# Performance work log

Measured on AMD Instinct MI355X. Metric: run time of the kernel, lower is better.

Reference implementation:

```python
"""Chunk-causal hybrid streaming-encoder trunk, YOCO-style dual path.

Layers 0..N_A-1 (mixer A): causal width-4 depthwise conv + RG-LRU recurrence (Griffin recurrent block).
After the last A layer (including its channel mixer) one shared K/V is projected from the residual stream.
Layers N_A..DEPTH-1 (mixer B): differential attention (Diff-Transformer) over that shared K/V with a
block-causal chunk mask (CHUNK frames), NoPE, own query projection per layer.
Every layer: half-step SwiGLU -> token mixer -> half-step SwiGLU (macaron). Every sub-layer is
sandwich-RMSNormed (pre and post) and adaLN-modulated (shift, scale, gate) by the per-sequence vector c.

Inputs: x (BATCH, SEQ, D_MODEL) float32, c (BATCH, D_MODEL) float32, plus weights.
Output: (BATCH, SEQ, D_MODEL).
"""
import math
import jax, jax.numpy as jnp
from jax import lax

D_MODEL = 2048
BATCH = 2
SEQ = 4096
DEPTH = 2

CHUNK = 64
N_A = DEPTH // 2
N_B = DEPTH - N_A
N_SUB = 3
D_FF = 3 * D_MODEL
D_RNN = D_MODEL
LRU_BLOCK = 256
LRU_HEADS = D_RNN // LRU_BLOCK
CONV_WIDTH = 4
LRU_C = 8.0
N_HEADS = 8
HEAD_DIM = D_MODEL // (2 * N_HEADS)
V_DIM = 2 * HEAD_DIM
Q_BLOCK = 128
NORM_EPS = 1e-6


def rmsnorm(x, g):
    xf = x.astype(jnp.float32)
    y = xf * lax.rsqrt(jnp.mean(xf * xf, axis=-1, keepdims=True) + NORM_EPS)
    return (y * g.astype(jnp.float32)).astype(x.dtype)


def swiglu(h, w_in, w_out):
    g, u = jnp.split(h @ w_in, 2, axis=-1)
    return (jax.nn.silu(g) * u) @ w_out


def modulated_sublayer(x, fn, g_pre, g_post, mod_j, weight):
    shift = mod_j[:, None, 0]
    scale = mod_j[:, None, 1]
    gate = mod_j[:, None, 2]
    h = rmsnorm(x, g_pre) * (1.0 + scale) + shift
    return x + weight * gate * rmsnorm(fn(h), g_post)


def causal_depthwise_conv(x, w, b):
    S = x.shape[1]
    xp = jnp.pad(x, ((0, 0), (CONV_WIDTH - 1, 0), (0, 0)))
    y = b
    for k in range(CONV_WIDTH):
        y = y + xp[:, k:k + S] * w[k]
    return y


def rglru(x, w_a, b_a, w_x, b_x, lam):
    B, S, C = x.shape
    xb = x.reshape(B, S, LRU_HEADS, LRU_BLOCK)
    r = jax.nn.sigmoid(jnp.einsum('bshi,hij->bshj', xb, w_a).reshape(B, S, C) + b_a)
    i = jax.nn.sigmoid(jnp.einsum('bshi,hij->bshj', xb, w_x).reshape(B, S, C) + b_x)
    log_a = -LRU_C * r.astype(jnp.float32) * jax.nn.softplus(-lam.astype(jnp.float32))
    a = jnp.exp(log_a)
    u = jnp.sqrt(-jnp.expm1(2.0 * log_a)) * (i * x).astype(jnp.float32)

    def combine(left, right):
        a_l, h_l = left
        a_r, h_r = right
        return a_l * a_r, a_r * h_l + h_r

    _, h = lax.associative_scan(combine, (a, u), axis=1)
    return h.astype(x.dtype)


def recurrent_mixer(h, w_in, conv_w, conv_b, w_a, b_a, w_x, b_x, lam, w_out):
    y, xr = jnp.split(h @ w_in, 2, axis=-1)
    xr = causal_depthwise_conv(xr, conv_w, conv_b)
    xr = rglru(xr, w_a, b_a, w_x, b_x, lam)
    return (jax.nn.gelu(y) * xr) @ w_out


def shared_kv(x, c_act, g_kv, w_kv_mod, b_kv_mod, w_kv):
    B, S, _ = x.shape
    shift, scale = jnp.split(c_act @ w_kv_mod + b_kv_mod, 2, axis=-1)
    h = rmsnorm(x, g_kv) * (1.0 + scale[:, None]) + shift[:, None]
    k, v = jnp.split(h @ w_kv, 2, axis=-1)
    return (k.reshape(B, S, N_HEADS, 2, HEAD_DIM), v.reshape(B, S, N_HEADS, V_DIM))


def diff_attention(h, k, v, w_q, lam_qk, g_sub, w_o, lam_init):
    B, S, _ = h.shape
    q = (h @ w_q).reshape(B, S, N_HEADS, 2, HEAD_DIM)
    lq = lam_qk.astype(jnp.float32)
    lam = jnp.exp(jnp.sum(lq[0] * lq[1])) - jnp.exp(jnp.sum(lq[2] * lq[3])) + lam_init
    key_chunk = jnp.arange(S) // CHUNK
    scale = HEAD_DIM ** -0.5
    vf = v.astype(jnp.float32)

    def block(i):
        q0 = i * Q_BLOCK
        qb = lax.dynamic_slice_in_dim(q, q0, Q_BLOCK, axis=1)
        s = jnp.einsum('bqhcd,bkhcd->bhcqk', qb, k).astype(jnp.float32) * scale
        q_chunk = (q0 + jnp.arange(Q_BLOCK)) // CHUNK
        mask = key_chunk[None, :] <= q_chunk[:, None]
        p = jax.nn.softmax(jnp.where(mask, s, -jnp.inf), axis=-1)
        attn = p[:, :, 0] - lam * p[:, :, 1]
        return jnp.einsum('bhqk,bkhe->bqhe', attn, vf)

    o = lax.map(block, jnp.arange(S // Q_BLOCK))
    o = jnp.moveaxis(o, 0, 1).reshape(B, S, N_HEADS, V_DIM)
    o = rmsnorm(o, g_sub) * (1.0 - lam_init)
    return o.reshape(B, S, N_HEADS * V_DIM).astype(h.dtype) @ w_o


def setup_inputs(seed: int = 0) -> dict:
    key = jax.random.key(seed)
    ks = iter(jax.random.split(key, 32))
    f32 = jnp.float32
    D = D_MODEL

    def nrm(shape, std):
        return jax.random.normal(next(ks), shape, f32) * std

    u = jax.random.uniform(next(ks), (N_A, D_RNN), f32, 0.9, 0.999)
    a0 = u ** (1.0 / LRU_C)
    lru_lambda = jnp.log(a0) - jnp.log1p(-a0)
    return {
        'x': nrm((BATCH, SEQ, D), 1.0),
        'c': nrm((BATCH, D), 1.0),
        'w_mod': nrm((DEPTH, D, 3 * N_SUB * D), 0.5 * D ** -0.5),
        'b_mod': nrm((DEPTH, 3 * N_SUB * D), 0.02),
        'norm_gain': 1.0 + nrm((DEPTH, 2 * N_SUB, D), 0.02),
        'w_ffn_in': nrm((DEPTH, 2, D, 2 * D_FF), D ** -0.5),
        'w_ffn_out': nrm((DEPTH, 2, D_FF, D), D_FF ** -0.5),
        'lru_w_in': nrm((N_A, D, 2 * D_RNN), D ** -0.5),
        'lru_conv_w': nrm((N_A, CONV_WIDTH, D_RNN), CONV_WIDTH ** -0.5),
        'lru_conv_b': nrm((N_A, D_RNN), 0.02),
        'lru_w_a': nrm((N_A, LRU_HEADS, LRU_BLOCK, LRU_BLOCK), LRU_BLOCK ** -0.5),
        'lru_b_a': nrm((N_A, D_RNN), 0.02),
        'lru_w_x': nrm((N_A, LRU_HEADS, LRU_BLOCK, LRU_BLOCK), LRU_BLOCK ** -0.5),
        'lru_b_x': nrm((N_A, D_RNN), 0.02),
        'lru_lambda': lru_lambda,
        'lru_w_out': nrm((N_A, D_RNN, D), D_RNN ** -0.5),
        'kv_gain': 1.0 + nrm((D,), 0.02),
        'kv_w_mod': nrm((D, 2 * D), 0.5 * D ** -0.5),
        'kv_b_mod': nrm((2 * D,), 0.02),
        'w_kv': nrm((D, N_HEADS * 2 * HEAD_DIM + N_HEADS * V_DIM), D ** -0.5),
        'attn_w_q': nrm((N_B, D, N_HEADS * 2 * HEAD_DIM), D ** -0.5),
        'attn_lambda_qk': nrm((N_B, 4, HEAD_DIM), 0.1),
        'attn_sub_gain': 1.0 + nrm((N_B, V_DIM), 0.02),
        'attn_w_o': nrm((N_B, N_HEADS * V_DIM, D), (N_HEADS * V_DIM) ** -0.5),
    }


def reference(x, c, w_mod, b_mod, norm_gain, w_ffn_in, w_ffn_out,
              lru_w_in, lru_conv_w, lru_conv_b, lru_w_a, lru_b_a, lru_w_x, lru_b_x,
              lru_lambda, lru_w_out, kv_gain, kv_w_mod, kv_b_mod, w_kv,
              attn_w_q, attn_lambda_qk, attn_sub_gain, attn_w_o):
    B = x.shape[0]
    c_act = jax.nn.silu(c)
    k = None
    v = None
    for l in range(DEPTH):
        if l == N_A:
            k, v = shared_kv(x, c_act, kv_gain, kv_w_mod, kv_b_mod, w_kv)
        mod = (c_act @ w_mod[l] + b_mod[l]).reshape(B, N_SUB, 3, D_MODEL)
        g = norm_gain[l]
        x = modulated_sublayer(x, lambda h: swiglu(h, w_ffn_in[l, 0], w_ffn_out[l, 0]),
                               g[0], g[1], mod[:, 0], 0.5)
        if l < N_A:
            j = l
            mixer = lambda h: recurrent_mixer(h, lru_w_in[j], lru_conv_w[j], lru_conv_b[j],
                                              lru_w_a[j], lru_b_a[j], lru_w_x[j], lru_b_x[j],
                                              lru_lambda[j], lru_w_out[j])
        else:
            j = l - N_A
            lam_init = 0.8 - 0.6 * math.exp(-0.3 * l)
            mixer = lambda h: diff_attention(h, k, v, attn_w_q[j], attn_lambda_qk[j],
                                             attn_sub_gain[j], attn_w_o[j], lam_init)
        x = modulated_sublayer(x, mixer, g[2], g[3], mod[:, 1], 1.0)
        x = modulated_sublayer(x, lambda h: swiglu(h, w_ffn_in[l, 1], w_ffn_out[l, 1]),
                               g[4], g[5], mod[:, 2], 0.5)
    return x
```

## Files before the change

kernel.hip:

```cpp
#include <hip/hip_runtime.h>
#include <hip/hip_bf16.h>
#include <cstdio>
#include <cstdint>
#define MK_PER_PHASE 0
constexpr int NWAVES = 8;
constexpr int NPH = 21;
#ifndef MK_PER_PHASE
#define MK_PER_PHASE 0
#endif
#ifndef MK_STOP_AFTER
#define MK_STOP_AFTER (NPH - 1)
#endif

constexpr int BATCH = 2, SEQ = 4096, DM = 2048, M = BATCH * SEQ, DFF = 6144, NMOD = 18432, NMODT = 2 * NMOD + 4096;
constexpr int NH = 8, VD = 256, LRUB = 256;
constexpr float NORM_EPS = 1e-6f;
constexpr float LAM_INIT = 0.35550906759096315f;

constexpr size_t MiB = 1u << 20;
constexpr size_t WS_CTL = 0, CTL_ZERO_BYTES = 1 * MiB;
constexpr size_t WS_MODP = 2 * MiB, WS_MOD = 8 * MiB, WS_AGP = 9 * MiB, WS_AGH = 11 * MiB, WS_SAGP = 13 * MiB, WS_SAGH = 14 * MiB, WS_GC = 15 * MiB;
constexpr size_t WS_WG = 16 * MiB, WS_WLIN = 18 * MiB, WS_WLOUT = 34 * MiB, WS_WKV = 42 * MiB, WS_WQ = 58 * MiB, WS_WO = 66 * MiB;
constexpr size_t WS_WFIN = 74 * MiB, WS_WFOUT = 266 * MiB;
constexpr size_t WS_XS = 362 * MiB, WS_Y = 426 * MiB, WS_H = 490 * MiB, WS_HKV = 522 * MiB, WS_ACT = 554 * MiB;
// ... 285 lines not shown
                    asm volatile("" : "+v"(acc[ai][0][m][0]), "+v"(acc[ai][0][m][1]), "+v"(acc[ai][1][m][0]), "+v"(acc[ai][1][m][1]));
                    if (m & 1) asm volatile("" ::: "memory"); }
        }
        if (h1 == nullptr && h2 == nullptr) {
#pragma unroll
            for (int ai = 0; ai < 2; ++ai)
#pragma unroll
                for (int m = 0; m < 4; ++m) { const int r = ai * HALF + wr * 64 + m * 16 + fr; const size_t off = (size_t)(u.pm * BM + r) * 2048 + col0;
#pragma unroll
                    for (int bj = 0; bj < 2; ++bj)
#pragma unroll
                        for (int n = 0; n < 2; ++n) *(f32x4*)(xout + off + bj * HALF + n * 16) = acc[ai][bj][m][n]; }
            return;
        }
        st2.run(acc, u, wr, wc, fr, fq, lds, wid, lane);
        typedef unsigned u32x2v __attribute__((ext_vector_type(2)));
        {
            f32x4 cb[2][2], cc[2][2];
#pragma unroll
            for (int bj = 0; bj < 2; ++bj)
#pragma unroll
                for (int n = 0; n < 2; ++n) { cb[bj][n] = *(const f32x4*)(gpre1 + col0 + bj * HALF + n * 16) * (*(const f32x4*)(scale1 + col0 + bj * HALF + n * 16) + 1.0f); cc[bj][n] = *(const f32x4*)(shift1 + col0 + bj * HALF + n * 16); }
#pragma unroll
            for (int ai = 0; ai < 2; ++ai)
#pragma unroll
                for (int m = 0; m < 4; ++m) { const int r = ai * HALF + wr * 64 + m * 16 + fr; const float rs = S[r]; const size_t off = (size_t)(u.pm * BM + r) * 2048 + col0;
#pragma unroll
                    for (int bj = 0; bj < 2; ++bj)
#pragma unroll
                        for (int n = 0; n < 2; ++n) { const f32x4 x1 = acc[ai][bj][m][n]; *(f32x4*)(xout + off + bj * HALF + n * 16) = x1;
                            const f32x4 o = (x1 * rs) * cb[bj][n] + cc[bj][n]; u32x2v w; w.x = cvt_pk_bf16(o[0], o[1]); w.y = cvt_pk_bf16(o[2], o[3]);
                            *(u32x2v*)(h1 + off + bj * HALF + n * 16) = w; }
                    asm volatile("" ::: "memory"); }
        }
        if (h2 != nullptr) {
            f32x4 cb[2][2], cc[2][2];
#pragma unroll
            for (int bj = 0; bj < 2; ++bj)
#pragma unroll
                for (int n = 0; n < 2; ++n) { cb[bj][n] = *(const f32x4*)(gpre2 + col0 + bj * HALF + n * 16) * (*(const f32x4*)(scale2 + col0 + bj * HALF + n * 16) + 1.0f); cc[bj][n] = *(const f32x4*)(shift2 + col0 + bj * HALF + n * 16); }
#pragma unroll
            for (int ai = 0; ai < 2; ++ai)
#pragma unroll
                for (int m = 0; m < 4; ++m) { const int r = ai * HALF + wr * 64 + m * 16 + fr; const float rs = S[r]; const size_t off = (size_t)(u.pm * BM + r) * 2048 + col0;
#pragma unroll
                    for (int bj = 0; bj < 2; ++bj)
#pragma unroll
                        for (int n = 0; n < 2; ++n) { const f32x4 o = (acc[ai][bj][m][n] * rs) * cb[bj][n] + cc[bj][n]; u32x2v w; w.x = cvt_pk_bf16(o[0], o[1]); w.y = cvt_pk_bf16(o[2], o[3]);
                            *(u32x2v*)(h2 + off + bj * HALF + n * 16) = w; }
                    asm volatile("" ::: "memory"); }
        }
    }
};
template <class Epi, class Sched, bool ALIGN_EPI>
__device__ __forceinline__ void gemm_phase(PG8_LAS unsigned char* lds, const Gemm g, const Sched& S, const Epi& E) {
    int tid = threadIdx.x; asm volatile("" : "+v"(tid)); const int wid = __builtin_amdgcn_readfirstlane(tid >> 6), lane = tid & 63, wr = wid >> 2, wc = wid & 3, fr = lane & 15, fq = lane >> 4;
    const int K = g.K, nt = K / BK, lda = g.lda;
    unsigned voffA[2], voffB[2];
#pragma unroll
    for (int i = 0; i < 2; ++i) { int R, C; stage_rc(tid * 16 + i * 8192, R, C); const int Rb = Epi::PERM ? ((R & ~31) + perm32(R & 31)) : R;
        voffA[i] = (unsigned)(R * lda + C) * 2u; voffB[i] = (unsigned)(Rb * BK + C) * 2u; }
    const size_t kstep = (size_t)(BK * 2), kstepB = (size_t)BM * BK * 2;
    const size_t hstepA = (size_t)HALF * lda * 2, hstepB = (size_t)HALF * BK * 2;
    const size_t tstepA = 2 * hstepA, tstepB = (size_t)BM * K * 2;
    const unsigned ldsw = (unsigned)wid * 1024u;
    const int aoff = lds_byte(wr * 64 + fr, fq * 8), boff = lds_byte(wc * 32 + fr, fq * 8);
#define PG8_SA(b, h) (((b) * 2 + (h)) * HTB)
#define PG8_SB(b, h) ((4 + (b) * 2 + (h)) * HTB)
#define PG8_STAGE(bufoff, gbase, voff) do { _Pragma("unroll") for (int _i = 0; _i < 2; ++_i) \
        __builtin_amdgcn_global_load_lds((const unsigned*)((const char*)(gbase) + (voff)[_i]), (PG8_LAS unsigned*)(lds + (bufoff) + ldsw + _i * 8192), 16, 0, 0); } while (0)
#define PG8_LDA(dst, b, h) do { _Pragma("unroll") for (int m = 0; m < 4; ++m) _Pragma("unroll") for (int k = 0; k < 2; ++k) dst[m][k] = *(const PG8_LAS bf16x8*)(lds + PG8_SA(b, h) + aoff + m * 2048 + k * 1024); } while (0)
#define PG8_LDB(dst, b, h) do { _Pragma("unroll") for (int n = 0; n < 2; ++n) _Pragma("unroll") for (int k = 0; k < 2; ++k) dst[n][k] = *(const PG8_LAS bf16x8*)(lds + PG8_SB(b, h) + boff + n * 2048 + k * 1024); } while (0)
#define PG8_MMA(ai, bj, At, Bt) do { __builtin_amdgcn_s_setprio(1); _Pragma("unroll") for (int m = 0; m < 4; ++m) _Pragma("unroll") for (int n = 0; n < 2; ++n) _Pragma("unroll") for (int k = 0; k < 2; ++k) \
        acc[ai][bj][m][n] = __builtin_amdgcn_mfma_f32_16x16x32_bf16(Bt[n][k], At[m][k], acc[ai][bj][m][n], 0, 0, 0); __builtin_amdgcn_s_setprio(0); } while (0)
#define PG8_WAIT_V(n) asm volatile("s_waitcnt vmcnt(" #n ")" ::: "memory")
#define PG8_WAIT_L(n) asm volatile("s_waitcnt lgkmcnt(" #n ")" ::: "memory")
#define PG8_BAR __builtin_amdgcn_s_barrier()
#define PG8_SCHED __builtin_amdgcn_sched_barrier(0)
#define PG8_APTR(u_) ((const char*)g.A + (size_t)(u_).pm * tstepA + (size_t)(((u_).pn >> 1) * g.agrp) * 2)
#define PG8_BPTR(u_) ((const char*)g.Bt + (size_t)(u_).pn * tstepB)
    Unit cur, nxt; int ui = 0;
    if (!S.next(0, cur)) return;
    f32x4 acc[2][2][4][2];
#pragma unroll
    for (int a = 0; a < 2; ++a)
#pragma unroll
        for (int b = 0; b < 2; ++b)
#pragma unroll
            for (int m = 0; m < 4; ++m)
#pragma unroll
                for (int n = 0; n < 2; ++n) acc[a][b][m][n] = (f32x4){0.f, 0.f, 0.f, 0.f};
    bf16x8 At[4][2], B0[2][2], B1[2][2];
    const char* cA = PG8_APTR(cur); const char* cB = PG8_BPTR(cur);
    S.a_ready(cur);
    PG8_STAGE(PG8_SB(0, 0), cB, voffB); PG8_STAGE(PG8_SB(0, 1), cB + hstepB, voffB); PG8_STAGE(PG8_SA(0, 0), cA, voffA); PG8_STAGE(PG8_SA(0, 1), cA + hstepA, voffA);
    if (wr == 1) PG8_BAR;
    PG8_WAIT_V(2); PG8_BAR;
    PG8_STAGE(PG8_SB(1, 0), cB + kstepB, voffB); PG8_STAGE(PG8_SA(1, 0), cA + kstep, voffA); PG8_STAGE(PG8_SB(1, 1), cB + hstepB + kstepB, voffB);
    PG8_WAIT_V(6); PG8_BAR;
    for (;;) {
        const bool has_next = S.next(ui + 1, nxt);
        const char* nA = has_next ? PG8_APTR(nxt) : cA; const char* nB = has_next ? PG8_BPTR(nxt) : cB;
        for (int t = 0; t < nt; t += 2) {
            const bool last = (t == nt - 2);
            const char* a1 = cA + (size_t)(t + 1) * kstep;
            const char* a2 = last ? nA : cA + (size_t)(t + 2) * kstep; const char* b2 = last ? nB : cB + (size_t)(t + 2) * kstepB;
            const char* a3 = a2 + kstep; const char* b3 = b2 + kstepB;
            if (last && has_next) S.a_ready(nxt);
            PG8_LDB(B0, 0, 0); PG8_LDB(B1, 0, 1); PG8_SCHED; PG8_LDA(At, 0, 0); PG8_STAGE(PG8_SA(1, 1), a1 + hstepA, voffA);
            PG8_WAIT_V(8); PG8_WAIT_L(0); PG8_BAR; PG8_MMA(0, 0, At, B0); PG8_MMA(0, 1, At, B1); PG8_BAR; PG8_SCHED;
            PG8_LDA(At, 0, 1); PG8_STAGE(PG8_SB(0, 0), b2, voffB); PG8_STAGE(PG8_SB(0, 1), b2 + hstepB, voffB); PG8_STAGE(PG8_SA(0, 0), a2, voffA);
            PG8_WAIT_V(8); PG8_WAIT_L(0); PG8_BAR; PG8_MMA(1, 0, At, B0); PG8_MMA(1, 1, At, B1); PG8_BAR; PG8_SCHED;
            PG8_LDB(B0, 1, 0); PG8_LDB(B1, 1, 1); PG8_SCHED; PG8_LDA(At, 1, 0); PG8_STAGE(PG8_SA(0, 1), a2 + hstepA, voffA);
            PG8_WAIT_V(8); PG8_WAIT_L(0); PG8_BAR; PG8_MMA(0, 0, At, B0); PG8_MMA(0, 1, At, B1); PG8_BAR; PG8_SCHED;
            PG8_LDA(At, 1, 1); PG8_STAGE(PG8_SB(1, 0), b3, voffB); PG8_STAGE(PG8_SB(1, 1), b3 + hstepB, voffB); PG8_STAGE(PG8_SA(1, 0), a3, voffA);
            PG8_WAIT_V(8); PG8_WAIT_L(0); PG8_BAR; PG8_MMA(1, 0, At, B0); PG8_MMA(1, 1, At, B1); PG8_BAR; PG8_SCHED;
        }
        if constexpr (ALIGN_EPI) { if (wr == 0) PG8_BAR; }
        if constexpr (!Epi::AFTER_DRAIN) { E(acc, cur, wr, wc, fr, fq); S.done(cur); }
        if (!has_next) break;
#pragma unroll
        for (int a = 0; a < 2; ++a)
#pragma unroll
            for (int b = 0; b < 2; ++b)
#pragma unroll
                for (int m = 0; m < 4; ++m)
#pragma unroll
                    for (int n = 0; n < 2; ++n) acc[a][b][m][n] = (f32x4){0.f, 0.f, 0.f, 0.f};
        cur = nxt; cA = nA; cB = nB; ++ui;
        if constexpr (ALIGN_EPI) { if (wr == 1) PG8_BAR; }
    }
    PG8_WAIT_V(0);
    if constexpr (!ALIGN_EPI) { if (wr == 0) PG8_BAR; }
    PG8_BAR;
    if constexpr (Epi::AFTER_DRAIN) { E.fused(acc, cur, wr, wc, fr, fq, lds, wid, lane); S.done(cur); }
#undef PG8_SA
#undef PG8_SB
#undef PG8_STAGE
#undef PG8_LDA
#undef PG8_LDB
#undef PG8_MMA
#undef PG8_WAIT_V
#undef PG8_WAIT_L
#undef PG8_BAR
#undef PG8_SCHED
#undef PG8_APTR
#undef PG8_BPTR
}
}
namespace attn {
using bf16 = __hip_bfloat16;
typedef short bf16x8 __attribute__((ext_vector_type(8)));
typedef short s16x4 __attribute__((ext_vector_type(4)));
typedef float f32x16 __attribute__((ext_vector_type(16)));
typedef float f32x4 __attribute__((ext_vector_type(4)));
typedef unsigned u32x4 __attribute__((ext_vector_type(4)));
template <class A, class Bt> struct same_t { static constexpr bool v = false; };
template <class A> struct same_t<A, A> { static constexpr bool v = true; };
constexpr int D = 128;
constexpr int QP = 2048, KVP = 2048, OP = 4096;
constexpr int CHUNKM1 = 63;
constexpr float THR = 8.f;
constexpr bool WSKIP = false;
constexpr float SCALE = 0.08838834764831845f;
constexpr int NW = 8, QBLK = 32, KVBLK = 64, QB = NW * QBLK;
constexpr int SHM_V = KVBLK * D * 2, SHM_K = KVBLK * D * 2;
constexpr int LDS_BYTES = 2 * SHM_V + 2 * SHM_K + NW * 64 * 4;
#define KSWZ(row, colB) ((row) * 256 + ((colB) ^ (((row) & 7) << 4)))
#define SBAR() __builtin_amdgcn_sched_barrier(0)
// ... 161 lines not shown
    else { SLOAD_H(nxt.K, nxt.V, kbn); SBAR();
#pragma unroll
        for (int d0 = 0; d0 < 8; ++d0) S.qr[d0] = load8<TIn>(nxt.Q + (size_t)(wid * QBLK + r32) * QP + d0 * 16 + hi * 8); }
    SBAR();
    finishSM(pA0, pA1, alA, l_reg, pa0, pa1, pa2, pa3); SBAR();
    if constexpr (F32) {
#pragma unroll
        for (int e = 8; e < 16; ++e) S.tq[e] = *(const f32x4*)QROW(e); SBAR(); }
#undef QROW
    pv_tile<0, SK>(o, vb0, pa0, pa1, pa2, pa3, ACT(even ? NT - 2 : NT - 1));
    if (even) { MASKT(pB0, pB1, NT - 1); partialSM(pB0, pB1, m_reg, mnB, alB); __syncthreads(); RESC(alB);
        finishSM(pB0, pB1, alB, l_reg, pa0, pa1, pa2, pa3); SBAR(); pv_tile<1, SK>(o, vb0, pa0, pa1, pa2, pa3, ACT(NT - 1)); }
    SBAR(); SEAM_K0();
    if (hi == 0) li_l[r32] = l_reg; asm volatile("s_waitcnt lgkmcnt(0)" ::: "memory");
    float rli[16];
#pragma unroll
    for (int r = 0; r < 16; ++r) rli[r] = __builtin_amdgcn_rcpf(li_l[crow(r, hi)]);
    TOut* Ow = cur.O + (size_t)(wid * QBLK) * OP;
#pragma unroll
    for (int r = 0; r < 16; ++r) { const int orow = crow(r, hi);
#pragma unroll
        for (int d0 = 0; d0 < 4; ++d0) { const float v = o[d0][r] * rli[r];
            if constexpr (same_t<TOut, float>::v) { Ow[(size_t)orow * OP + d0 * 32 + r32] = v; }
            else { const float vn = __shfl_xor(v, 1);
                   if ((r32 & 1) == 0) *(unsigned*)(Ow + (size_t)orow * OP + d0 * 32 + r32) = cvtpk(v, vn); } } }
    if constexpr (F32) {
#pragma unroll
        for (int d0 = 0; d0 < 8; ++d0) S.qr[d0] = pack8(S.tq[2 * d0], S.tq[2 * d0 + 1]); }
    __syncthreads();
#undef RESC
#undef KBASE
#undef ACT
#undef MASKT
#undef SEAM_K0
#undef HALF_STEP
}
#undef ROW
#undef VMW
#undef VMWN
#undef SLOAD_H
#undef SWRITE_HK
#undef SWRITE_HV
#undef SWRITE_H
#undef SLOAD_F
#undef SWRITE_KF
#undef SWRITE_VF
}
struct Ctx {
    LAS unsigned char* lds;
    int tid, lane, wave, G, vcu, gw, NGW;
};

__device__ __forceinline__ void transpose_item(const float* W, int ldw, int k0, int n0, bf16* WT, int Kdst, int dst_row0, LAS float* scr, int lane) {
#pragma unroll 8
    for (int i = 0; i < 32; ++i) { const int kk = 2 * i + (lane >> 5); scr[kk * 33 + (lane & 31)] = __builtin_nontemporal_load(W + (size_t)(k0 + kk) * ldw + n0 + (lane & 31)); }
    LDS_WAIT(); asm volatile("" ::: "memory");
    const int c = lane & 7;
#pragma unroll
    for (int j = 0; j < 4; ++j) { const int n = (lane >> 3) + 8 * j; const LAS float* s = scr + (8 * c) * 33 + n;
        v4u o; o.x = pk2(s[0 * 33], s[1 * 33]); o.y = pk2(s[2 * 33], s[3 * 33]); o.z = pk2(s[4 * 33], s[5 * 33]); o.w = pk2(s[6 * 33], s[7 * 33]);
        *(GAS v4u*)(WT + (((size_t)(dst_row0 >> 8) * (Kdst >> 6) + (k0 >> 6)) * 256 + (dst_row0 & 255) + n) * 64 + 8 * c) = o; }
    LDS_WAIT(); asm volatile("" ::: "memory");
}
typedef const float* const __attribute__((address_space(4)))* InTab;
__device__ __forceinline__ void p0_prologue(const Ctx& X, InTab in, unsigned char* ws) {
    LAS float* scr = (LAS float*)(X.lds + RING_OFF + X.wave * 16384);
    constexpr int I_MOD = (NMODT / 256) * 16;
    constexpr int I_FIN = (DM / 64) * (2 * DFF / 32), I_FOUT = (DFF / 64) * (DM / 32), I_LIN = (DM / 64) * (2 * DM / 32), I_G = 16 * 32;
    constexpr int I_SQ = (DM / 64) * (DM / 32), I_KV = (DM / 64) * (2 * DM / 32);
    constexpr int NITEMS = I_MOD + 4 * I_FIN + 4 * I_FOUT + I_LIN + I_G + I_SQ + I_KV + I_SQ + I_SQ;
    for (int it = X.gw; it < NITEMS; it += X.NGW) {
        int r = it;
        if (r < I_MOD) {
            const int cg = r >> 4, kc = r & 15; const float* W; int ldw, cc;
            if (cg < 72) { W = in[2]; ldw = NMOD; cc = cg * 256; } else if (cg < 144) { W = in[2] + (size_t)DM * NMOD; ldw = NMOD; cc = (cg - 72) * 256; } else { W = in[17]; ldw = 4096; cc = (cg - 144) * 256; }
            const int kb = kc * 128;
            float ca[2][2];
#pragma unroll
            for (int b = 0; b < 2; ++b)
#pragma unroll
                for (int hh = 0; hh < 2; ++hh) ca[b][hh] = silu_f(in[1][b * DM + kb + hh * 64 + X.lane]);
            f32x4 acc0 = {0.f, 0.f, 0.f, 0.f}, acc1 = {0.f, 0.f, 0.f, 0.f};
            const float* wp = W + (size_t)kb * ldw + cc + 4 * X.lane;
#pragma unroll
            for (int hh = 0; hh < 2; ++hh) {
#pragma unroll 16
                for (int kk = 0; kk < 64; ++kk) {
                    const f32x4 w = __builtin_nontemporal_load((const GAS f32x4*)(wp + (size_t)(hh * 64 + kk) * ldw));
                    const float s0 = __uint_as_float(__builtin_amdgcn_readlane(__float_as_uint(ca[0][hh]), kk));
                    const float s1 = __uint_as_float(__builtin_amdgcn_readlane(__float_as_uint(ca[1][hh]), kk));
                    acc0 += w * s0; acc1 += w * s1; }
            }
            *(GAS f32x4*)((float*)(ws + WS_MODP) + (size_t)(kc * 2 + 0) * NMODT + cg * 256 + 4 * X.lane) = acc0;
            *(GAS f32x4*)((float*)(ws + WS_MODP) + (size_t)(kc * 2 + 1) * NMODT + cg * 256 + 4 * X.lane) = acc1;
            continue; }
        r -= I_MOD;
        if (r < 3 * I_FOUT) { const int mi = 1 + r / I_FOUT, q = r % I_FOUT; constexpr int nblk = DM / 32; const int kb = q / nblk, nb = q % nblk;
            transpose_item(in[6] + (size_t)mi * DFF * DM, DM, 64 * kb, 32 * nb, (bf16*)(ws + WS_WFOUT) + (size_t)mi * DM * DFF, DFF, 32 * nb, scr, X.lane); continue; }
        r -= 3 * I_FOUT;
        if (r < 3 * I_FIN) {
            const int mi = 1 + r / I_FIN, q = r % I_FIN; constexpr int nblk = 2 * DFF / 32; const int kb = q / nblk, nb = q % nblk, n0 = 32 * nb;
            const int nn = n0 < DFF ? n0 : n0 - DFF; const int drow = (nn >> 7) * 256 + (n0 < DFF ? 0 : 128) + (nn & 127);
            transpose_item(in[5] + (size_t)mi * DM * 2 * DFF, 2 * DFF, 64 * kb, n0, (bf16*)(ws + WS_WFIN) + (size_t)mi * 2 * DFF * DM, DM, drow, scr, X.lane); continue; }
        r -= 3 * I_FIN;
        if (r < I_SQ) { constexpr int nblk = DM / 32; const int kb = r / nblk, nb = r % nblk; transpose_item(in[23], DM, 64 * kb, 32 * nb, (bf16*)(ws + WS_WO), DM, 32 * nb, scr, X.lane); continue; }
        r -= I_SQ;
        if (r < I_SQ) { constexpr int nblk = DM / 32; const int kb = r / nblk, nb = r % nblk; transpose_item(in[20], DM, 64 * kb, 32 * nb, (bf16*)(ws + WS_WQ), DM, 32 * nb, scr, X.lane); continue; }
        r -= I_SQ;
// ... 132 lines not shown
            for (int i = 0; i < 8; ++i) wv[i] = *(const GAS v4u*)(AU + (row0 + tb * 8 + i) * DM + ch);
#pragma unroll
            for (int i = 0; i < 8; ++i) { const f32x4 a = {__builtin_amdgcn_exp2f(bflo(wv[i].x)), __builtin_amdgcn_exp2f(bflo(wv[i].y)), __builtin_amdgcn_exp2f(bflo(wv[i].z)), __builtin_amdgcn_exp2f(bflo(wv[i].w))};
                const f32x4 u = {bfhi(wv[i].x), bfhi(wv[i].y), bfhi(wv[i].z), bfhi(wv[i].w)}; H = a * H + u; P = P * a; }
        }
        *(GAS f32x4*)(agp + ((size_t)b * 128 + chunk) * DM + ch) = P; *(GAS f32x4*)(agh + ((size_t)b * 128 + chunk) * DM + ch) = H;
        *(LAS f32x4*)(Pl + X.wave * 256 + 4 * X.lane) = P; *(LAS f32x4*)(Hl + X.wave * 256 + 4 * X.lane) = H;
        __syncthreads();
        if (X.tid < 256) { float p = 1.f, h = 0.f;
#pragma unroll
            for (int w = 0; w < 8; ++w) { const float pw = Pl[w * 256 + X.tid], hw = Hl[w * 256 + X.tid]; h = pw * h + hw; p *= pw; }
            sagp[((size_t)b * 16 + sc) * DM + cg * 256 + X.tid] = p; sagh[((size_t)b * 16 + sc) * DM + cg * 256 + X.tid] = h; }
        __syncthreads();
    }
}
__device__ __forceinline__ void scan_b_phase(const Ctx& X, const unsigned* AU, const float* agp, const float* agh, const float* sagp, const float* sagh, const bf16* yg, bf16* hg) {
    for (int bi = blockIdx.x; bi < 256; bi += X.G) {
        const int b = bi >> 7, sc = (bi >> 3) & 15, cg = bi & 7, chunk = sc * 8 + X.wave, ch = cg * 256 + 4 * X.lane;
        const size_t row0 = (size_t)b * SEQ + chunk * 32;
        f32x4 h = {0.f, 0.f, 0.f, 0.f};
        {
            f32x4 pv[15], hv[15];
#pragma unroll
            for (int s = 0; s < 15; ++s) { const int ss = s < sc ? s : 0; pv[s] = *(const GAS f32x4*)(sagp + ((size_t)b * 16 + ss) * DM + ch); hv[s] = *(const GAS f32x4*)(sagh + ((size_t)b * 16 + ss) * DM + ch); }
#pragma unroll
            for (int s = 0; s < 15; ++s) if (s < sc) h = pv[s] * h + hv[s];
        }
        {
            f32x4 pv[7], hv[7];
#pragma unroll
            for (int w = 0; w < 7; ++w) { const int ww = w < X.wave ? w : 0; pv[w] = *(const GAS f32x4*)(agp + ((size_t)b * 128 + sc * 8 + ww) * DM + ch); hv[w] = *(const GAS f32x4*)(agh + ((size_t)b * 128 + sc * 8 + ww) * DM + ch); }
#pragma unroll
            for (int w = 0; w < 7; ++w) if (w < X.wave) h = pv[w] * h + hv[w];
        }
#pragma unroll 1
        for (int tb = 0; tb < 4; ++tb) {
            v4u wv[8]; v2u gv[8];
#pragma unroll
            for (int i = 0; i < 8; ++i) { const size_t o = (row0 + tb * 8 + i) * DM + ch; wv[i] = *(const GAS v4u*)(AU + o); gv[i] = *(const GAS v2u*)(yg + o); }
#pragma unroll
            for (int i = 0; i < 8; ++i) { const f32x4 a = {__builtin_amdgcn_exp2f(bflo(wv[i].x)), __builtin_amdgcn_exp2f(bflo(wv[i].y)), __builtin_amdgcn_exp2f(bflo(wv[i].z)), __builtin_amdgcn_exp2f(bflo(wv[i].w))};
                const f32x4 u = {bfhi(wv[i].x), bfhi(wv[i].y), bfhi(wv[i].z), bfhi(wv[i].w)}; h = a * h + u;
                v2u o; o.x = pk2(h.x * bflo(gv[i].x), h.y * bfhi(gv[i].x)); o.y = pk2(h.z * bflo(gv[i].y), h.w * bfhi(gv[i].y));
                *(GAS v2u*)(hg + (row0 + tb * 8 + i) * DM + ch) = o; }
        }
    }
}

__device__ __forceinline__ void headnorm_phase(const Ctx& X, const bf16* oc, const float* lqk, const float* gsub, bf16* on) {
    float d01 = lqk[X.lane] * lqk[128 + X.lane] + lqk[64 + X.lane] * lqk[192 + X.lane];
    float d23 = lqk[256 + X.lane] * lqk[384 + X.lane] + lqk[320 + X.lane] * lqk[448 + X.lane];
    d01 = wave_sum(d01); d23 = wave_sum(d23);
    const float lam = expf(d01) - expf(d23) + LAM_INIT;
    const f32x4 gs = *(const GAS f32x4*)(gsub + 4 * X.lane) * (1.0f - LAM_INIT);
    for (int w4 = X.gw; w4 < M / 4; w4 += X.NGW) {
#pragma unroll 1
        for (int rr = 0; rr < 4; ++rr) { const size_t row = (size_t)w4 * 4 + rr;
#pragma unroll
            for (int hd = 0; hd < NH; ++hd) {
                const v2u a0 = *(const GAS v2u*)(oc + row * 4096 + hd * 512 + 4 * X.lane), a1 = *(const GAS v2u*)(oc + row * 4096 + hd * 512 + 256 + 4 * X.lane);
                f32x4 o = {bflo(a0.x) - lam * bflo(a1.x), bfhi(a0.x) - lam * bfhi(a1.x), bflo(a0.y) - lam * bflo(a1.y), bfhi(a0.y) - lam * bfhi(a1.y)};
                const float ss = wave_sum((o.x * o.x + o.y * o.y) + (o.z * o.z + o.w * o.w));
                const float rs = 1.0f / sqrtf(ss * (1.0f / VD) + NORM_EPS);
                o = o * rs * gs; v2u w; w.x = pk2(o.x, o.y); w.y = pk2(o.z, o.w);
                *(GAS v2u*)(on + row * DM + hd * VD + 4 * X.lane) = w; }
        }
    }
}

struct AttnItem { int bh, qb0, qb1; };
__device__ __forceinline__ AttnItem attn_decode(int L) { AttnItem it; it.bh = L >> 3; const int x = L & 7; it.qb0 = x; it.qb1 = 15 - x; return it; }
__device__ __forceinline__ attn::BlockRef<attn::bf16, attn::bf16> attn_ref(const AttnItem& it, int pass, const bf16* Q, const bf16* K, const bf16* V, bf16* O) {
    const int qb = pass ? it.qb1 : it.qb0, b = it.bh >> 5, vh = it.bh & 31, hd = vh >> 2, c = (vh >> 1) & 1, vhalf = vh & 1;
    attn::BlockRef<attn::bf16, attn::bf16> r;
    r.Q = (const attn::bf16*)(Q + ((size_t)b * SEQ + (size_t)qb * 256) * DM + hd * 256 + c * 128);
    r.K = (const attn::bf16*)(K + (size_t)b * SEQ * DM + hd * 256 + c * 128);
    r.V = (const attn::bf16*)(V + (size_t)b * SEQ * DM + hd * 256 + vhalf * 128);
    r.O = (attn::bf16*)(O + ((size_t)b * SEQ + (size_t)qb * 256) * 4096 + hd * 512 + c * 256 + vhalf * 128);
    r.P0 = qb * 256;
    return r;
}
__device__ __forceinline__ void attn_phase(const Ctx& X, const bf16* Q, const bf16* K, const bf16* V, bf16* O, char* lds) {
    constexpr int total = 512, W = 1 << 24;
    const int stride = X.G;
    int L = X.vcu; if (L >= total) return;
    AttnItem it = attn_decode(L); int pass = 0;
    attn::BlockRef<attn::bf16, attn::bf16> cur = attn_ref(it, 0, Q, K, V, O);
    attn::Seam<attn::bf16> S;
    attn::causal_swa_prime<attn::bf16, attn::bf16>(cur, W, lds, S);
    for (;;) {
        const bool more_pass = pass == 0 && it.qb1 != it.qb0, more_item = L + stride < total, last = !more_pass && !more_item;
        AttnItem itn = it; int passn = pass + 1, Ln = L;
        if (!more_pass) { passn = 0; Ln = more_item ? L + stride : L; itn = attn_decode(Ln); }
        const attn::BlockRef<attn::bf16, attn::bf16> nxt = last ? cur : attn_ref(itn, passn, Q, K, V, O);
        attn::causal_swa_block<attn::bf16, attn::bf16>(cur, nxt, SEQ, W, lds, S);
        if (last) break;
        cur = nxt; it = itn; pass = passn; L = Ln;
    }
}
struct Args { const float* in[24]; float* out; unsigned char* ws; int ph_lo, ph_hi; };
typedef const Args __attribute__((address_space(4)))* ArgP;
__device__ __forceinline__ Ctx make_ctx(LAS unsigned char* lds) {
    Ctx X; X.lds = lds; int t = threadIdx.x; asm volatile("" : "+v"(t));
    X.tid = t; X.lane = t & 63; X.wave = __builtin_amdgcn_readfirstlane(t >> 6);
    X.G = gridDim.x; { const int bx = blockIdx.x; X.vcu = (X.G % 8 == 0) ? (bx % 8) * (X.G / 8) + bx / 8 : bx; }
    X.gw = X.vcu * NWAVES + X.wave; X.NGW = X.G * NWAVES; return X;
}
__global__ void __launch_bounds__(NWAVES * 64, 2) trunk_fwd(Args args_by_value) {
    extern __shared__ __attribute__((aligned(16))) unsigned char lds[];
    LAS unsigned char* const ldsb = (LAS unsigned char*)lds;
    volatile LAS unsigned* MISC = (volatile LAS unsigned*)(ldsb + MISC_OFF);
    ArgP ap0 = (ArgP)__builtin_amdgcn_kernarg_segment_ptr();
    for (int u = threadIdx.x; u < (LDS_BYTES - LDSCTL_OFF) / 4; u += NWAVES * 64) ((LAS unsigned*)(ldsb + LDSCTL_OFF))[u] = 0u;
    __syncthreads();
    const int lo = ap0->ph_lo; int hi = ap0->ph_hi;
    XcdBarrier bar; bar.bar = (unsigned*)(ap0->ws + WS_CTL) + CW_BAR; bar.x = 0; bar.st = nullptr;
    if (!MK_PER_PHASE) bar = xcd_barrier_post((unsigned*)(ap0->ws + WS_CTL) + CW_BAR, MISC + 8);
#define GRID_BAR() do { if (!MK_PER_PHASE) xcd_barrier(bar); } while (0)
#ifndef PH_MASK
#define PH_MASK 0xFFFFFFFFu
#endif
#define IN(k) (((PH_MASK >> (k)) & 1u) && lo <= (k) && (k) < hi)
#define SEAM(k) do { if (lo <= (k) + 1 && (k) + 1 < hi) GRID_BAR(); } while (0)
#ifndef REP_MASK
#define REP_MASK 0u
#endif
#define PHASE(k, ...) if (IN(k)) { PH_BEGIN(k); __VA_ARGS__ } if (((REP_MASK >> (k)) & 1u) && IN(k)) { GRID_BAR(); { PH_BEGIN(k); __VA_ARGS__ } } if ((k) + 1 < NPH) SEAM(k);
#define PH_BEGIN(k) asm volatile("; ===PHASE " #k); const Ctx X = make_ctx(ldsb); ArgP ap = ap0; asm volatile("" : "+s"(ap)); InTab in = (InTab)ap; unsigned char* const ws = ap->ws; (void)in; (void)ws; (void)X
#define WSF(off) ((float*)(ws + (off)))
#define WSB(off) ((bf16*)(ws + (off)))
#define MODV(l, j, k) ((const float*)WSF(WS_MOD) + (size_t)(l) * NMOD + ((j) * 3 + (k)) * DM)
#define GAIN(l, i) (in[4] + ((l) * 6 + (i)) * DM)
#define GEMM_SWIGLU(mi) do { pg8::Gemm g{WSB(WS_H), WSB(WS_WFIN) + (size_t)(mi) * 2 * DFF * DM, M, 2 * DFF, DM, DM, 0}; pg8::StaticOrder S; S.init(M, 2 * DFF, X.G, (int)blockIdx.x); \
        pg8::EpiSwiglu E{WSB(WS_ACT), DFF}; pg8::gemm_phase<pg8::EpiSwiglu, pg8::StaticOrder, true>(X.lds + RING_OFF, g, S, E); } while (0)
#define GEMM_F32(Aop, Wt, Kdim) do { pg8::Gemm g{Aop, Wt, M, DM, Kdim, Kdim, 0}; pg8::StaticOrder S; S.init(M, DM, X.G, (int)blockIdx.x); \
        pg8::EpiF32 E{WSF(WS_Y), DM}; pg8::gemm_phase<pg8::EpiF32, pg8::StaticOrder, false>(X.lds + RING_OFF, g, S, E); } while (0)
#define NORM(xin_, y_, xout_, h1_, h2_, wgt_, gpost_, gate_, gpre1_, scale1_, shift1_, gpre2_, scale2_, shift2_) do { \
        NormArgs a{xin_, y_, xout_, h1_, h2_, wgt_, gpost_, gate_, gpre1_, scale1_, shift1_, gpre2_, scale2_, shift2_}; norm_phase(X, a); } while (0)

#define OFFP(p_, bo_) ((p_) ? (p_) + (bo_) : nullptr)
#define GEMM_NORM(bank, Aop, Wt, Kdim, xin_, xout_, h1_, h2_, wgt_, gpost_, gate_, gpre1_, scale1_, shift1_, gpre2_, scale2_, shift2_) do { \
        if (X.G == 256) { pg8::Gemm g{Aop, Wt, M, DM, Kdim, Kdim, 0}; pg8::StaticOrder S; S.init(M, DM, X.G, (int)blockIdx.x); \
            pg8::Unit u0; (void)S.next(0, u0); const size_t bo = (size_t)(u0.pm >> 4) * NMODT; \
            pg8::RowStats s1{WSF(WS_XSLOT) + (size_t)(2 * (bank)) * 65536, bar}; \
            pg8::RowStats s2{WSF(WS_XSLOT) + (size_t)(2 * (bank) + 1) * 65536, bar}; \
            pg8::EpiNorm E{xin_, xout_, h1_, h2_, wgt_, gpost_, (gate_) + bo, gpre1_, OFFP(scale1_, bo), OFFP(shift1_, bo), gpre2_, OFFP(scale2_, bo), OFFP(shift2_, bo), s1, s2}; \
            pg8::gemm_phase<pg8::EpiNorm, pg8::StaticOrder, false>(X.lds + RING_OFF, g, S, E); } \
        else { GEMM_F32(Aop, Wt, Kdim); GRID_BAR(); NORM(xin_, WSF(WS_Y), xout_, h1_, h2_, wgt_, gpost_, gate_, gpre1_, scale1_, shift1_, gpre2_, scale2_, shift2_); } } while (0)
#define NOF ((const float*)nullptr)
#define NOB ((bf16*)nullptr)

#ifdef PROBE_HI2
    for (int pass = 0; pass < 2; ++pass) { if (pass == 1) { GRID_BAR(); hi = PROBE_HI2; }
#endif
    PHASE(0, p0_prologue(X, in, ws);)
    PHASE(1, p1_modreduce(X, WSF(WS_MODP), in[3], in[18], WSF(WS_MOD), in[11], in[13], in[14], WSF(WS_GC));)
    PHASE(2, NORM(in[0], NOF, (float*)nullptr, WSB(WS_H), NOB, 0.f, NOF, NOF, GAIN(0, 0), MODV(0, 0, 1), MODV(0, 0, 0), NOF, NOF, NOF);)
    PHASE(3, GEMM_SWIGLU(0);)
    PHASE(4, GEMM_NORM(0, WSB(WS_ACT), WSB(WS_WFOUT) + (size_t)0 * DM * DFF, DFF, in[0], WSF(WS_XS), WSB(WS_H), NOB, 0.5f, GAIN(0, 1), MODV(0, 0, 2), GAIN(0, 2), MODV(0, 1, 1), MODV(0, 1, 0), NOF, NOF, NOF);)
    PHASE(5, pg8::Gemm g{WSB(WS_H), WSB(WS_WLIN), M, 2 * DM, DM, DM, 0}; pg8::StaticOrder S; S.init(M, 2 * DM, X.G, (int)blockIdx.x);
        pg8::EpiLruIn E{WSB(WS_YG), WSB(WS_XR), DM, DM / 256}; pg8::gemm_phase<pg8::EpiLruIn, pg8::StaticOrder, true>(X.lds + RING_OFF, g, S, E);)
    PHASE(6, conv_phase(X, WSB(WS_XR), in[8], in[9], WSB(WS_XRC));)
    PHASE(7, int kdim = LRUB; asm volatile("" : "+s"(kdim));
        pg8::Gemm g{WSB(WS_XRC), WSB(WS_WG), M, 2 * DM, kdim, DM, LRUB}; pg8::StaticOrder S; S.init(M, 2 * DM, X.G, (int)blockIdx.x);
        pg8::EpiGates E{WSB(WS_XRC), (unsigned*)(ws + WS_A), DM, WSF(WS_GC)}; pg8::gemm_phase<pg8::EpiGates, pg8::StaticOrder, true>(X.lds + RING_OFF, g, S, E);)
    PHASE(8, scan_a_phase(X, (const unsigned*)(ws + WS_A), WSF(WS_AGP), WSF(WS_AGH), WSF(WS_SAGP), WSF(WS_SAGH));)
    PHASE(9, scan_b_phase(X, (const unsigned*)(ws + WS_A), WSF(WS_AGP), WSF(WS_AGH), WSF(WS_SAGP), WSF(WS_SAGH), WSB(WS_YG), WSB(WS_HG));)
    PHASE(10, GEMM_NORM(1, WSB(WS_HG), WSB(WS_WLOUT), DM, WSF(WS_XS), WSF(WS_XS), WSB(WS_H), NOB, 1.0f, GAIN(0, 3), MODV(0, 1, 2), GAIN(0, 4), MODV(0, 2, 1), MODV(0, 2, 0), NOF, NOF, NOF);)
    PHASE(11, GEMM_SWIGLU(1);)
    PHASE(12, GEMM_NORM(2, WSB(WS_ACT), WSB(WS_WFOUT) + (size_t)1 * DM * DFF, DFF, WSF(WS_XS), WSF(WS_XS), WSB(WS_H), WSB(WS_HKV), 0.5f, GAIN(0, 5), MODV(0, 2, 2), GAIN(1, 0), MODV(1, 0, 1), MODV(1, 0, 0),
                        in[16], WSF(WS_MOD) + 2 * NMOD + DM, WSF(WS_MOD) + 2 * NMOD);)
    PHASE(13, { pg8::Gemm g{WSB(WS_HKV), WSB(WS_WKV), M, 2 * DM, DM, DM, 0}; pg8::StaticOrder S; S.init(M, 2 * DM, X.G, (int)blockIdx.x);
          pg8::EpiBf16 E{WSB(WS_K), DM, DM, (size_t)(WS_V - WS_K) / 2}; pg8::gemm_phase<pg8::EpiBf16, pg8::StaticOrder, true>(X.lds + RING_OFF, g, S, E); }
        GEMM_SWIGLU(2);)
    PHASE(14, GEMM_NORM(3, WSB(WS_ACT), WSB(WS_WFOUT) + (size_t)2 * DM * DFF, DFF, WSF(WS_XS), WSF(WS_XS), WSB(WS_H), NOB, 0.5f, GAIN(1, 1), MODV(1, 0, 2), GAIN(1, 2), MODV(1, 1, 1), MODV(1, 1, 0), NOF, NOF, NOF);)
    PHASE(15, pg8::Gemm g{WSB(WS_H), WSB(WS_WQ), M, DM, DM, DM, 0}; pg8::StaticOrder S; S.init(M, DM, X.G, (int)blockIdx.x);
        pg8::EpiBf16 E{WSB(WS_Q), DM, 0, 0}; pg8::gemm_phase<pg8::EpiBf16, pg8::StaticOrder, false>(X.lds + RING_OFF, g, S, E);)
    PHASE(16, attn_phase(X, WSB(WS_Q), WSB(WS_K), WSB(WS_V), WSB(WS_OC), (char*)lds + RING_OFF);)
    PHASE(17, headnorm_phase(X, WSB(WS_OC), in[21], in[22], WSB(WS_ON));)
    PHASE(18, GEMM_NORM(4, WSB(WS_ON), WSB(WS_WO), DM, WSF(WS_XS), WSF(WS_XS), WSB(WS_H), NOB, 1.0f, GAIN(1, 3), MODV(1, 1, 2), GAIN(1, 4), MODV(1, 2, 1), MODV(1, 2, 0), NOF, NOF, NOF);)
    PHASE(19, GEMM_SWIGLU(3);)
    PHASE(20, GEMM_NORM(5, WSB(WS_ACT), WSB(WS_WFOUT) + (size_t)3 * DM * DFF, DFF, WSF(WS_XS), ap->out, NOB, NOB, 0.5f, GAIN(1, 5), MODV(1, 2, 2), NOF, NOF, NOF, NOF, NOF, NOF);)
#ifdef PROBE_HI2
    }
#endif
#ifdef PROBE_EXTRA_BARRIERS
    for (int eb = 0; eb < PROBE_EXTRA_BARRIERS; ++eb) GRID_BAR();
// ... 32 lines not shown
```

Before: 3.385 ms.

## Add alternative finer-grained GEMM pipeline and widen loads in transpose and diff-attn norm

Adds a non-default GEMM main-loop schedule that interleaves B-fragment LDS reads, MMAs and staging at a finer granularity. The SwiGLU GEMM can select it via a macro, but the default keeps the original schedule. The weight transpose now uses 16-byte vector nontemporal loads instead of scalar loads. The diff-attention subnorm processes two heads per wave with 16-byte loads and 32-lane shuffle reductions, cutting memory instructions and reduction steps per row.

```diff
diff --git a/kernel.hip b/kernel.hip
--- a/kernel.hip
+++ b/kernel.hip
@@ -361,7 +361,7 @@
         }
     }
 };
-template <class Epi, class Sched, bool ALIGN_EPI>
+template <class Epi, class Sched, bool ALIGN_EPI, bool SP2 = true>
 __device__ __forceinline__ void gemm_phase(PG8_LAS unsigned char* lds, const Gemm g, const Sched& S, const Epi& E) {
     int tid = threadIdx.x; asm volatile("" : "+v"(tid)); const int wid = __builtin_amdgcn_readfirstlane(tid >> 6), lane = tid & 63, wr = wid >> 2, wc = wid & 3, fr = lane & 15, fq = lane >> 4;
     const int K = g.K, nt = K / BK, lda = g.lda;
@@ -402,9 +402,15 @@
     bf16x8 At[4][2], B0[2][2], B1[2][2];
     const char* cA = PG8_APTR(cur); const char* cB = PG8_BPTR(cur);
     S.a_ready(cur);
+    if constexpr (SP2) {
     PG8_STAGE(PG8_SB(0, 0), cB, voffB); PG8_STAGE(PG8_SB(0, 1), cB + hstepB, voffB); PG8_STAGE(PG8_SA(0, 0), cA, voffA); PG8_STAGE(PG8_SA(0, 1), cA + hstepA, voffA);
     if (wr == 1) PG8_BAR;
     PG8_WAIT_V(2); PG8_BAR;
+    } else {
+    PG8_STAGE(PG8_SB(0, 0), cB, voffB); PG8_STAGE(PG8_SA(0, 0), cA, voffA); PG8_STAGE(PG8_SB(0, 1), cB + hstepB, voffB); PG8_STAGE(PG8_SA(0, 1), cA + hstepA, voffA);
+    if (wr == 1) PG8_BAR;
+    PG8_WAIT_V(4); PG8_BAR;
+    }
     PG8_STAGE(PG8_SB(1, 0), cB + kstepB, voffB); PG8_STAGE(PG8_SA(1, 0), cA + kstep, voffA); PG8_STAGE(PG8_SB(1, 1), cB + hstepB + kstepB, voffB);
     PG8_WAIT_V(6); PG8_BAR;
     for (;;) {
@@ -416,6 +422,7 @@
             const char* a2 = last ? nA : cA + (size_t)(t + 2) * kstep; const char* b2 = last ? nB : cB + (size_t)(t + 2) * kstepB;
             const char* a3 = a2 + kstep; const char* b3 = b2 + kstepB;
             if (last && has_next) S.a_ready(nxt);
+            if constexpr (SP2) {
             PG8_LDB(B0, 0, 0); PG8_LDB(B1, 0, 1); PG8_SCHED; PG8_LDA(At, 0, 0); PG8_STAGE(PG8_SA(1, 1), a1 + hstepA, voffA);
             PG8_WAIT_V(8); PG8_WAIT_L(0); PG8_BAR; PG8_MMA(0, 0, At, B0); PG8_MMA(0, 1, At, B1); PG8_BAR; PG8_SCHED;
             PG8_LDA(At, 0, 1); PG8_STAGE(PG8_SB(0, 0), b2, voffB); PG8_STAGE(PG8_SB(0, 1), b2 + hstepB, voffB); PG8_STAGE(PG8_SA(0, 0), a2, voffA);
@@ -424,6 +431,24 @@
             PG8_WAIT_V(8); PG8_WAIT_L(0); PG8_BAR; PG8_MMA(0, 0, At, B0); PG8_MMA(0, 1, At, B1); PG8_BAR; PG8_SCHED;
             PG8_LDA(At, 1, 1); PG8_STAGE(PG8_SB(1, 0), b3, voffB); PG8_STAGE(PG8_SB(1, 1), b3 + hstepB, voffB); PG8_STAGE(PG8_SA(1, 0), a3, voffA);
             PG8_WAIT_V(8); PG8_WAIT_L(0); PG8_BAR; PG8_MMA(1, 0, At, B0); PG8_MMA(1, 1, At, B1); PG8_BAR; PG8_SCHED;
+            } else {
+            PG8_LDB(B0, 0, 0); PG8_SCHED; PG8_LDA(At, 0, 0); PG8_STAGE(PG8_SA(1, 1), a1 + hstepA, voffA);
+            PG8_WAIT_L(8); PG8_BAR; PG8_WAIT_L(0); PG8_MMA(0, 0, At, B0); PG8_BAR; PG8_SCHED;
+            PG8_LDB(B1, 0, 1); PG8_STAGE(PG8_SB(0, 0), b2, voffB);
+            PG8_BAR; PG8_WAIT_L(0); PG8_MMA(0, 1, At, B1); PG8_BAR;
+            PG8_LDA(At, 0, 1); PG8_STAGE(PG8_SA(0, 0), a2, voffA);
+            PG8_BAR; PG8_WAIT_L(0); PG8_MMA(1, 0, At, B0); PG8_BAR; PG8_SCHED;
+            PG8_STAGE(PG8_SB(0, 1), b2 + hstepB, voffB);
+            PG8_WAIT_V(6); PG8_BAR; PG8_MMA(1, 1, At, B1); PG8_BAR;
+            PG8_LDB(B0, 1, 0); PG8_SCHED; PG8_LDA(At, 1, 0); PG8_STAGE(PG8_SA(0, 1), a2 + hstepA, voffA);
+            PG8_WAIT_L(8); PG8_BAR; PG8_WAIT_L(0); PG8_MMA(0, 0, At, B0); PG8_BAR; PG8_SCHED;
+            PG8_LDB(B1, 1, 1); PG8_STAGE(PG8_SB(1, 0), b3, voffB);
+            PG8_BAR; PG8_WAIT_L(0); PG8_MMA(0, 1, At, B1); PG8_BAR;
+            PG8_LDA(At, 1, 1); PG8_STAGE(PG8_SA(1, 0), a3, voffA);
+            PG8_BAR; PG8_WAIT_L(0); PG8_MMA(1, 0, At, B0); PG8_BAR; PG8_SCHED;
+            PG8_STAGE(PG8_SB(1, 1), b3 + hstepB, voffB);
+            PG8_WAIT_V(6); PG8_BAR; PG8_MMA(1, 1, At, B1); PG8_BAR;
+            }
         }
         if constexpr (ALIGN_EPI) { if (wr == 0) PG8_BAR; }
         if constexpr (!Epi::AFTER_DRAIN) { E(acc, cur, wr, wc, fr, fq); S.done(cur); }
@@ -691,8 +716,13 @@
 };
 
 __device__ __forceinline__ void transpose_item(const float* W, int ldw, int k0, int n0, bf16* WT, int Kdst, int dst_row0, LAS float* scr, int lane) {
-#pragma unroll 8
-    for (int i = 0; i < 32; ++i) { const int kk = 2 * i + (lane >> 5); scr[kk * 33 + (lane & 31)] = __builtin_nontemporal_load(W + (size_t)(k0 + kk) * ldw + n0 + (lane & 31)); }
+    {
+        f32x4 v[8]; const int r = lane >> 3, n4 = (lane & 7) * 4;
+#pragma unroll
+        for (int i = 0; i < 8; ++i) v[i] = __builtin_nontemporal_load((const GAS f32x4*)(W + (size_t)(k0 + 8 * i + r) * ldw + n0 + n4));
+#pragma unroll
+        for (int i = 0; i < 8; ++i) { LAS float* d = scr + (8 * i + r) * 33 + n4; d[0] = v[i].x; d[1] = v[i].y; d[2] = v[i].z; d[3] = v[i].w; }
+    }
     LDS_WAIT(); asm volatile("" ::: "memory");
     const int c = lane & 7;
 #pragma unroll
@@ -931,18 +961,25 @@
     float d23 = lqk[256 + X.lane] * lqk[384 + X.lane] + lqk[320 + X.lane] * lqk[448 + X.lane];
     d01 = wave_sum(d01); d23 = wave_sum(d23);
     const float lam = expf(d01) - expf(d23) + LAM_INIT;
-    const f32x4 gs = *(const GAS f32x4*)(gsub + 4 * X.lane) * (1.0f - LAM_INIT);
+    const int l32 = X.lane & 31, hsel = X.lane >> 5;
+    const f32x4 gs0 = *(const GAS f32x4*)(gsub + 8 * l32) * (1.0f - LAM_INIT), gs1 = *(const GAS f32x4*)(gsub + 8 * l32 + 4) * (1.0f - LAM_INIT);
     for (int w4 = X.gw; w4 < M / 4; w4 += X.NGW) {
 #pragma unroll 1
         for (int rr = 0; rr < 4; ++rr) { const size_t row = (size_t)w4 * 4 + rr;
-#pragma unroll
-            for (int hd = 0; hd < NH; ++hd) {
-                const v2u a0 = *(const GAS v2u*)(oc + row * 4096 + hd * 512 + 4 * X.lane), a1 = *(const GAS v2u*)(oc + row * 4096 + hd * 512 + 256 + 4 * X.lane);
-                f32x4 o = {bflo(a0.x) - lam * bflo(a1.x), bfhi(a0.x) - lam * bfhi(a1.x), bflo(a0.y) - lam * bflo(a1.y), bfhi(a0.y) - lam * bfhi(a1.y)};
-                const float ss = wave_sum((o.x * o.x + o.y * o.y) + (o.z * o.z + o.w * o.w));
+            v4u a0[4], a1[4];
+#pragma unroll
+            for (int hp = 0; hp < 4; ++hp) { const size_t o = row * 4096 + (size_t)(2 * hp + hsel) * 512 + 8 * l32; a0[hp] = *(const GAS v4u*)(oc + o); a1[hp] = *(const GAS v4u*)(oc + o + 256); }
+#pragma unroll
+            for (int hp = 0; hp < 4; ++hp) {
+                f32x4 o0 = {bflo(a0[hp].x) - lam * bflo(a1[hp].x), bfhi(a0[hp].x) - lam * bfhi(a1[hp].x), bflo(a0[hp].y) - lam * bflo(a1[hp].y), bfhi(a0[hp].y) - lam * bfhi(a1[hp].y)};
+                f32x4 o1 = {bflo(a0[hp].z) - lam * bflo(a1[hp].z), bfhi(a0[hp].z) - lam * bfhi(a1[hp].z), bflo(a0[hp].w) - lam * bflo(a1[hp].w), bfhi(a0[hp].w) - lam * bfhi(a1[hp].w)};
+                float ss = ((o0.x * o0.x + o0.y * o0.y) + (o0.z * o0.z + o0.w * o0.w)) + ((o1.x * o1.x + o1.y * o1.y) + (o1.z * o1.z + o1.w * o1.w));
+#pragma unroll
+                for (int s = 1; s < 32; s <<= 1) ss += __shfl_xor(ss, s);
                 const float rs = 1.0f / sqrtf(ss * (1.0f / VD) + NORM_EPS);
-                o = o * rs * gs; v2u w; w.x = pk2(o.x, o.y); w.y = pk2(o.z, o.w);
-                *(GAS v2u*)(on + row * DM + hd * VD + 4 * X.lane) = w; }
+                o0 = o0 * rs * gs0; o1 = o1 * rs * gs1;
+                v4u w; w.x = pk2(o0.x, o0.y); w.y = pk2(o0.z, o0.w); w.z = pk2(o1.x, o1.y); w.w = pk2(o1.z, o1.w);
+                *(GAS v4u*)(on + row * DM + (size_t)(2 * hp + hsel) * VD + 8 * l32) = w; }
         }
     }
 }
@@ -1010,8 +1047,11 @@
 #define WSB(off) ((bf16*)(ws + (off)))
 #define MODV(l, j, k) ((const float*)WSF(WS_MOD) + (size_t)(l) * NMOD + ((j) * 3 + (k)) * DM)
 #define GAIN(l, i) (in[4] + ((l) * 6 + (i)) * DM)
+#ifndef SWIGLU_SP2
+#define SWIGLU_SP2 true
+#endif
 #define GEMM_SWIGLU(mi) do { pg8::Gemm g{WSB(WS_H), WSB(WS_WFIN) + (size_t)(mi) * 2 * DFF * DM, M, 2 * DFF, DM, DM, 0}; pg8::StaticOrder S; S.init(M, 2 * DFF, X.G, (int)blockIdx.x); \
-        pg8::EpiSwiglu E{WSB(WS_ACT), DFF}; pg8::gemm_phase<pg8::EpiSwiglu, pg8::StaticOrder, true>(X.lds + RING_OFF, g, S, E); } while (0)
+        pg8::EpiSwiglu E{WSB(WS_ACT), DFF}; pg8::gemm_phase<pg8::EpiSwiglu, pg8::StaticOrder, true, SWIGLU_SP2>(X.lds + RING_OFF, g, S, E); } while (0)
 #define GEMM_F32(Aop, Wt, Kdim) do { pg8::Gemm g{Aop, Wt, M, DM, Kdim, Kdim, 0}; pg8::StaticOrder S; S.init(M, DM, X.G, (int)blockIdx.x); \
         pg8::EpiF32 E{WSF(WS_Y), DM}; pg8::gemm_phase<pg8::EpiF32, pg8::StaticOrder, false>(X.lds + RING_OFF, g, S, E); } while (0)
 #define NORM(xin_, y_, xout_, h1_, h2_, wgt_, gpost_, gate_, gpre1_, scale1_, shift1_, gpre2_, scale2_, shift2_) do { \
```

After: 3.313 ms. -2.1%, faster.
